# Kernel optimization log

Hardware: AMD Instinct MI355X
Metric: run time of the kernel (lower is better)

Reference implementation:

```python
"""Hybrid conditioned decoder trunk: DEPTH layers of (parallel-head-group token mixing + PEER channel mixing).

Inputs:
  x               (BATCH, SEQ, D_MODEL)  residual stream
  c               (BATCH, D_MODEL)       per-sequence conditioning vector
  rel_bias        (N_BUCKETS, N_Q_HEADS) T5 relative-position bias table, shared by all layers
  per-layer parameters stacked on a leading DEPTH axis (see setup_inputs)
Output:
  (BATCH, SEQ, D_MODEL)

Each layer:
  h   = RMSNorm(x) * (1 + scale1) + shift1                       (adaLN from c)
  P   = h @ W_in, columns split into head groups of three mixers:
        A: short gated conv      y = B * conv3(C * h_c)
        B: sliding-window GQA (window 128) + QK-norm + T5 bias + per-head sinks
        C: chunked spatial gating y = u * (tril(W_s) LN(v) + b) inside 128-position chunks
  x   = x + gate1 * (concat_g RMSNorm_g(y_g) @ W_out)
  h2  = RMSNorm(x) * (1 + scale2) + shift2
  x   = x + gate2 * PEER(h2)   (product-key retrieval over 128^2 single-neuron experts)
"""
import math
import jax, jax.numpy as jnp
from jax import lax
import numpy as np

D_MODEL = 1024
BATCH = 8
SEQ = 4096
DEPTH = 4

D_MIX = D_MODEL
HEAD_DIM = 64
N_Q_HEADS = 8
N_KV_HEADS = 2
GQA_GROUP = N_Q_HEADS // N_KV_HEADS
D_ATTN = N_Q_HEADS * HEAD_DIM
D_KV = N_KV_HEADS * HEAD_DIM
WINDOW = 128
ATT_BLOCK = 128
N_BUCKETS = 32
MAX_DISTANCE = 128
D_CONV = D_MIX // 4
CONV_WIDTH = 3
D_SGU = D_MIX // 4
SGU_GROUPS = 4
SGU_GROUP_DIM = D_SGU // SGU_GROUPS
SGU_CHUNK = 128
IN_SPLITS = (D_ATTN, D_KV, D_KV, D_CONV, D_CONV, D_CONV, D_SGU, D_SGU)
D_IN = D_ATTN + 2 * D_KV + 3 * D_CONV + 2 * D_SGU
PEER_HEADS = 8
PEER_TOPK = 16
N_KEYS = 128
N_EXPERTS = N_KEYS * N_KEYS
PEER_QDIM = 256
PEER_HALF = PEER_QDIM // 2
PEER_TOKEN_BLOCK = 128
EPS = 1e-6
NEG_INF = -1e30


def rms_norm(x, g):
    xf = x.astype(jnp.float32)
    y = xf * lax.rsqrt(jnp.mean(xf * xf, axis=-1, keepdims=True) + EPS)
    return (y * g.astype(jnp.float32)).astype(x.dtype)


def t5_causal_bucket(dist):
    max_exact = N_BUCKETS // 2
    d = jnp.maximum(dist, 0)
    log_ratio = jnp.log(jnp.maximum(d, 1).astype(jnp.float32) / max_exact) / math.log(MAX_DISTANCE / max_exact)
    large = max_exact + (log_ratio * (N_BUCKETS - max_exact)).astype(jnp.int32)
    large = jnp.minimum(large, N_BUCKETS - 1)
    return jnp.where(d < max_exact, d, large)


def sliding_window_attention(q, k, v, sink, rel_bias):
    B, S = q.shape[0], q.shape[1]
    nb = S // ATT_BLOCK
    qb = q.reshape(B, nb, ATT_BLOCK, N_KV_HEADS, GQA_GROUP, HEAD_DIM)
    kb = k.reshape(B, nb, ATT_BLOCK, N_KV_HEADS, HEAD_DIM)
    vb = v.reshape(B, nb, ATT_BLOCK, N_KV_HEADS, HEAD_DIM)

    def with_prev(t):
        prev = jnp.pad(t[:, :-1], ((0, 0), (1, 0), (0, 0), (0, 0), (0, 0)))
        return jnp.concatenate([prev, t], axis=2)

    kw, vw = with_prev(kb), with_prev(vb)
    logits = jnp.einsum('bnqkgd,bnskd->bnkgqs', qb, kw,
                        preferred_element_type=jnp.float32) * (HEAD_DIM ** -0.5)
    q_idx = jnp.arange(ATT_BLOCK)[:, None]
    s_idx = jnp.arange(2 * ATT_BLOCK)[None, :]
    dist = q_idx + ATT_BLOCK - s_idx
    in_window = (dist >= 0) & (dist < WINDOW)
    blk = jnp.arange(nb)[:, None, None]
    key_exists = (blk * ATT_BLOCK + s_idx[None] - ATT_BLOCK) >= 0
    mask = in_window[None] & key_exists
    bias = rel_bias.astype(jnp.float32)[t5_causal_bucket(dist)]
    bias = bias.transpose(2, 0, 1).reshape(N_KV_HEADS, GQA_GROUP, ATT_BLOCK, 2 * ATT_BLOCK)
    logits = jnp.where(mask[None, :, None, None], logits + bias, NEG_INF)
    sink_l = sink.astype(jnp.float32).reshape(1, 1, N_KV_HEADS, GQA_GROUP, 1, 1)
    m = jnp.maximum(jnp.max(logits, axis=-1, keepdims=True), sink_l)
    p = jnp.exp(logits - m)
    p = p / (jnp.sum(p, axis=-1, keepdims=True) + jnp.exp(sink_l - m))
    out = jnp.einsum('bnkgqs,bnskd->bnqkgd', p.astype(v.dtype), vw)
    return out.reshape(B, S, D_ATTN)


def short_conv_mixer(b_gate, c_gate, h, conv_w):
    S = h.shape[1]
    z = c_gate * h
    zp = jnp.pad(z, ((0, 0), (CONV_WIDTH - 1, 0), (0, 0)))
    conv = zp[:, 0:S] * conv_w[0]
    for j in range(1, CONV_WIDTH):
        conv = conv + zp[:, j:j + S] * conv_w[j]
    return b_gate * conv


def chunked_spatial_gating(u, v, w_s, b_s):
    B, S = u.shape[0], u.shape[1]
    nc = S // SGU_CHUNK
    vf = v.astype(jnp.float32).reshape(B, S, SGU_GROUPS, SGU_GROUP_DIM)
    mu = jnp.mean(vf, axis=-1, keepdims=True)
    var = jnp.mean(jnp.square(vf - mu), axis=-1, keepdims=True)
    vn = ((vf - mu) * lax.rsqrt(var + EPS)).astype(v.dtype)
    vn = vn.reshape(B, nc, SGU_CHUNK, SGU_GROUPS, SGU_GROUP_DIM)
    causal = jnp.tril(jnp.ones((SGU_CHUNK, SGU_CHUNK), dtype=w_s.dtype))
    w = w_s * causal[None]
    mixed = jnp.einsum('gts,bnsgc->bntgc', w, vn) + b_s.T[None, None, :, :, None]
    return u * mixed.reshape(B, S, D_SGU)


def peer_ffn(h, w_pq, sub_keys, expert_down, expert_up):
    B, S, D = h.shape
    tokens = h.reshape(-1, PEER_TOKEN_BLOCK, D)

    def block(t):
        T = t.shape[0]
        q = (t @ w_pq).reshape(T, PEER_HEADS, 2, PEER_HALF)
        s = jnp.einsum('thpk,hpnk->thpn', q, sub_keys, preferred_element_type=jnp.float32)
        top_s, top_i = lax.top_k(s, PEER_TOPK)
        cand_s = top_s[:, :, 0, :, None] + top_s[:, :, 1, None, :]
        cand_i = top_i[:, :, 0, :, None] * N_KEYS + top_i[:, :, 1, None, :]
        best_s, best_pos = lax.top_k(cand_s.reshape(T, PEER_HEADS, PEER_TOPK * PEER_TOPK), PEER_TOPK)
        experts = jnp.take_along_axis(cand_i.reshape(T, PEER_HEADS, PEER_TOPK * PEER_TOPK), best_pos, axis=-1)
        gate = jax.nn.softmax(best_s, axis=-1)
        u = expert_down[experts]
        act = jax.nn.gelu(jnp.einsum('td,thkd->thk', t, u, preferred_element_type=jnp.float32),
                          approximate=False)
        wgt = (gate * act).astype(t.dtype)
        vv = expert_up[experts]
        return jnp.einsum('thk,thkd->td', wgt, vv)

    return lax.map(block, tokens).reshape(B, S, D)


def hybrid_layer(x, c_act, rel_bias, w_ada, b_ada, norm1_g, norm2_g, w_in, q_norm_g, k_norm_g,
                 attn_sink, conv_w, sgu_w, sgu_b, out_norm_g, w_out, peer_wq, peer_sub_keys,
                 peer_down, peer_up):
    B, S = x.shape[0], x.shape[1]
    mod = (c_act @ w_ada + b_ada)[:, None, :]
    sh1, sc1, g1, sh2, sc2, g2 = jnp.split(mod, 6, axis=-1)
    h = rms_norm(x, norm1_g) * (1 + sc1) + sh1
    proj = h @ w_in
    split_pts = [int(i) for i in np.cumsum(IN_SPLITS)[:-1]]
    q, k, v, cb, cc, ch, su, sv = jnp.split(proj, split_pts, axis=-1)
    q = rms_norm(q.reshape(B, S, N_Q_HEADS, HEAD_DIM), q_norm_g)
    k = rms_norm(k.reshape(B, S, N_KV_HEADS, HEAD_DIM), k_norm_g)
    v = v.reshape(B, S, N_KV_HEADS, HEAD_DIM)
    y_attn = sliding_window_attention(q, k, v, attn_sink, rel_bias)
    y_conv = short_conv_mixer(cb, cc, ch, conv_w)
    y_sgu = chunked_spatial_gating(su, sv, sgu_w, sgu_b)
    ga, gc, gs = jnp.split(out_norm_g, [D_ATTN, D_ATTN + D_CONV])
    merged = jnp.concatenate([rms_norm(y_attn, ga), rms_norm(y_conv, gc), rms_norm(y_sgu, gs)], axis=-1)
    x = x + g1 * (merged @ w_out)
    h2 = rms_norm(x, norm2_g) * (1 + sc2) + sh2
    x = x + g2 * peer_ffn(h2, peer_wq, peer_sub_keys, peer_down, peer_up)
    return x


def setup_inputs(seed: int = 0) -> dict:
    key = jax.random.key(seed)
    ks = jax.random.split(key, 20)
    f32 = jnp.float32
    nrm = lambda k, shape, s: jax.random.normal(k, shape, f32) * s
    return {
        "x": nrm(ks[0], (BATCH, SEQ, D_MODEL), 1.0),
        "c": nrm(ks[1], (BATCH, D_MODEL), 1.0),
        "rel_bias": nrm(ks[2], (N_BUCKETS, N_Q_HEADS), 0.5),
        "w_ada": nrm(ks[3], (DEPTH, D_MODEL, 6 * D_MODEL), 0.5 * D_MODEL ** -0.5),
        "b_ada": nrm(ks[4], (DEPTH, 6 * D_MODEL), 0.02),
        "norm1_g": 1.0 + nrm(ks[5], (DEPTH, D_MODEL), 0.02),
        "norm2_g": 1.0 + nrm(ks[6], (DEPTH, D_MODEL), 0.02),
        "w_in": nrm(ks[7], (DEPTH, D_MODEL, D_IN), D_MODEL ** -0.5),
        "q_norm_g": 1.0 + nrm(ks[8], (DEPTH, HEAD_DIM), 0.02),
        "k_norm_g": 1.0 + nrm(ks[9], (DEPTH, HEAD_DIM), 0.02),
        "attn_sink": nrm(ks[10], (DEPTH, N_Q_HEADS), 0.5),
        "conv_w": nrm(ks[11], (DEPTH, CONV_WIDTH, D_CONV), CONV_WIDTH ** -0.5),
        "sgu_w": nrm(ks[12], (DEPTH, SGU_GROUPS, SGU_CHUNK, SGU_CHUNK), SGU_CHUNK ** -0.5),
        "sgu_b": 1.0 + nrm(ks[13], (DEPTH, SGU_GROUPS, SGU_CHUNK), 0.02),
        "out_norm_g": 1.0 + nrm(ks[14], (DEPTH, D_MIX), 0.02),
        "w_out": nrm(ks[15], (DEPTH, D_MIX, D_MODEL), D_MIX ** -0.5),
        "peer_wq": nrm(ks[16], (DEPTH, D_MODEL, PEER_HEADS * PEER_QDIM), D_MODEL ** -0.5),
        "peer_sub_keys": nrm(ks[17], (DEPTH, PEER_HEADS, 2, N_KEYS, PEER_HALF), PEER_HALF ** -0.5),
        "peer_down": nrm(ks[18], (DEPTH, N_EXPERTS, D_MODEL), D_MODEL ** -0.5),
        "peer_up": nrm(ks[19], (DEPTH, N_EXPERTS, D_MODEL), 0.5 * PEER_HEADS ** -0.5),
    }


def reference(x, c, rel_bias, w_ada, b_ada, norm1_g, norm2_g, w_in, q_norm_g, k_norm_g, attn_sink,
              conv_w, sgu_w, sgu_b, out_norm_g, w_out, peer_wq, peer_sub_keys, peer_down, peer_up):
    c_act = jax.nn.silu(c)
    for l in range(DEPTH):
        x = hybrid_layer(x, c_act, rel_bias, w_ada[l], b_ada[l], norm1_g[l], norm2_g[l], w_in[l],
                         q_norm_g[l], k_norm_g[l], attn_sink[l], conv_w[l], sgu_w[l], sgu_b[l],
                         out_norm_g[l], w_out[l], peer_wq[l], peer_sub_keys[l], peer_down[l], peer_up[l])
    return x
```

## Files before the change

kernel.hip:

```cpp
#include <hip/hip_runtime.h>
#include <cstdio>
#include <cstdint>
#include <hip/hip_cooperative_groups.h>
namespace cg = cooperative_groups;


namespace op {
#define DI __device__ __forceinline__
typedef unsigned short bf16_t;
typedef short bf16x8 __attribute__((ext_vector_type(8)));
typedef float f32x16 __attribute__((ext_vector_type(16)));
typedef float f32x2 __attribute__((ext_vector_type(2)));
typedef unsigned u32x4 __attribute__((ext_vector_type(4)));
typedef unsigned u32x2 __attribute__((ext_vector_type(2)));
typedef __bf16 bf16v2 __attribute__((ext_vector_type(2)));
constexpr int D = 1024, NB = 8, S = 4096, DEPTH = 4, T = NB * S, NTILE = T / 128;
constexpr float EPS = 1e-6f;
constexpr int PL_SEID = 0, PL_SWGT = 32768, PL_END = 98304, PL_RIDX = 98304;
constexpr int LDS_EPI = 32768, LDS_SSQ = 102400, LDS_RSTD1 = 110592, LDS_BIAS = 128 * 1024, LDS_BYTES = 132 * 1024;
constexpr int REP_GEMM = 1, REP_ROUTE = 1, REP_MIX = 1, REP_NORM = 1, REP_P0 = 1;
#define MFMA32(a, b, c) __builtin_amdgcn_mfma_f32_32x32x16_bf16((a), (b), (c), 0, 0, 0)

DI unsigned pk2(float lo, float hi) { f32x2 v = {lo, hi}; return __builtin_bit_cast(unsigned, __builtin_convertvector(v, bf16v2)); }
DI int opaque_v(int x) { asm volatile("" : "+v"(x)); return x; }
DI int opaque_s(int x) { asm volatile("" : "+s"(x)); return x; }
DI int crow(int reg, int hh) { return (reg & 3) + 8 * (reg >> 2) + 4 * hh; }
template <int CTRL> DI float dppf(float v) { return __int_as_float(__builtin_amdgcn_update_dpp(0, __float_as_int(v), CTRL, 0xf, 0xf, true)); }
template <int CTRL> DI int dppi(int v) { return __builtin_amdgcn_update_dpp(0, v, CTRL, 0xf, 0xf, true); }
DI float red16_sum(float v) { v += dppf<0xB1>(v); v += dppf<0x4E>(v); v += dppf<0x141>(v); v += dppf<0x140>(v); return v; }
DI float red16_max(float v) { v = fmaxf(v, dppf<0xB1>(v)); v = fmaxf(v, dppf<0x4E>(v)); v = fmaxf(v, dppf<0x141>(v)); v = fmaxf(v, dppf<0x140>(v)); return v; }
DI float x16_sum(float v) { auto s = __builtin_amdgcn_permlane16_swap(__float_as_uint(v), __float_as_uint(v), false, false); return __uint_as_float(s[0]) + __uint_as_float(s[1]); }
DI float x32_sum(float v) { auto s = __builtin_amdgcn_permlane32_swap(__float_as_uint(v), __float_as_uint(v), false, false); return __uint_as_float(s[0]) + __uint_as_float(s[1]); }
DI float x16_max(float v) { auto s = __builtin_amdgcn_permlane16_swap(__float_as_uint(v), __float_as_uint(v), false, false); return fmaxf(__uint_as_float(s[0]), __uint_as_float(s[1])); }
DI float x32_max(float v) { auto s = __builtin_amdgcn_permlane32_swap(__float_as_uint(v), __float_as_uint(v), false, false); return fmaxf(__uint_as_float(s[0]), __uint_as_float(s[1])); }
DI float red32_sum(float v) { return x16_sum(red16_sum(v)); }
DI float wave_sum(float v) { return x32_sum(x16_sum(red16_sum(v))); }
DI float wave_max(float v) { return x32_max(x16_max(red16_max(v))); }

DI int col_perm(int npos, int mode) {
    if (mode == 1 && npos >= 1024 && npos < 1536) { const int q = npos - 1024, w = q >> 6, nb = (q >> 5) & 1, r = q & 31; return (nb ? 1280 : 1024) + 32 * w + r; }
    return npos;
}
DI void conv_wfrag_item(const float* __restrict__ W, int N, int KB, bf16_t* __restrict__ WF, int gid, int mode) {
    const int l = gid & 63, kb = (gid >> 6) % KB, nbt = (gid >> 6) / KB, r = l & 31, hh = l >> 5;
    const int n = col_perm(nbt * 32 + r, mode);
    const float* p = W + (size_t)(kb * 16 + 8 * hh) * N + n;
    float v[8];
#pragma unroll
    for (int j = 0; j < 8; ++j) v[j] = p[(size_t)j * N];
    u32x4 o; o.x = pk2(v[0], v[1]); o.y = pk2(v[2], v[3]); o.z = pk2(v[4], v[5]); o.w = pk2(v[6], v[7]);
    *(u32x4*)(WF + (size_t)gid * 8) = o;
}

DI void norm_to_frag(const float* __restrict__ x, const float* __restrict__ g, const float* __restrict__ sh, const float* __restrict__ sc, bf16_t* __restrict__ hA, float* rstd_lds, int tile, int tid, bool have_rstd) {
    tid = opaque_v(tid); tile = opaque_s(tile);
    const int w = tid >> 6, lane = tid & 63;
    float cg[16], cs[16], ch[16];
#pragma unroll
    for (int j = 0; j < 2; ++j)
#pragma unroll
        for (int q = 0; q < 2; ++q) {
            const int c = 512 * j + 8 * lane + 4 * q;
            const float4 a = *(const float4*)(g + c), b = *(const float4*)(sc + c), d = *(const float4*)(sh + c);
            cg[8 * j + 4 * q] = a.x * (1.f + b.x); cg[8 * j + 4 * q + 1] = a.y * (1.f + b.y); cg[8 * j + 4 * q + 2] = a.z * (1.f + b.z); cg[8 * j + 4 * q + 3] = a.w * (1.f + b.w);
            ch[8 * j + 4 * q] = d.x; ch[8 * j + 4 * q + 1] = d.y; ch[8 * j + 4 * q + 2] = d.z; ch[8 * j + 4 * q + 3] = d.w;
            cs[8 * j + 4 * q] = 0.f; cs[8 * j + 4 * q + 1] = 0.f; cs[8 * j + 4 * q + 2] = 0.f; cs[8 * j + 4 * q + 3] = 0.f;
        }
    (void)cs;
#pragma unroll 8
    for (int rr = 0; rr < 16; ++rr) {
        const int row = w * 16 + rr;
        const float* xr = x + ((size_t)tile * 128 + row) * D + 8 * lane;
        float v[16];
#pragma unroll
        for (int j = 0; j < 2; ++j)
#pragma unroll
            for (int q = 0; q < 2; ++q) { const float4 a = *(const float4*)(xr + 512 * j + 4 * q); v[8 * j + 4 * q] = a.x; v[8 * j + 4 * q + 1] = a.y; v[8 * j + 4 * q + 2] = a.z; v[8 * j + 4 * q + 3] = a.w; }
        float r;
        if (have_rstd) r = rstd_lds[row];
        else {
            float ss = 0.f;
#pragma unroll
            for (int e = 0; e < 16; ++e) ss += v[e] * v[e];
            r = rsqrtf(wave_sum(ss) * (1.f / D) + EPS);
        }
        bf16_t* orow = hA + ((size_t)tile * 128 + row) * D + 8 * lane;
#pragma unroll
        for (int j = 0; j < 2; ++j) {
            u32x4 o;
            o.x = pk2(v[8 * j] * r * cg[8 * j] + ch[8 * j], v[8 * j + 1] * r * cg[8 * j + 1] + ch[8 * j + 1]);
            o.y = pk2(v[8 * j + 2] * r * cg[8 * j + 2] + ch[8 * j + 2], v[8 * j + 3] * r * cg[8 * j + 3] + ch[8 * j + 3]);
            o.z = pk2(v[8 * j + 4] * r * cg[8 * j + 4] + ch[8 * j + 4], v[8 * j + 5] * r * cg[8 * j + 5] + ch[8 * j + 5]);
            o.w = pk2(v[8 * j + 6] * r * cg[8 * j + 6] + ch[8 * j + 6], v[8 * j + 7] * r * cg[8 * j + 7] + ch[8 * j + 7]);
            *(u32x4*)(orow + 512 * j) = o;
        }
    }
}

template <int ORIENT>
DI void kloop(f32x16 (&acc)[4][2], const bf16_t* __restrict__ At, const bf16_t* __restrict__ W0, const bf16_t* __restrict__ W1, char* lds, int tid, int lane) {
    tid = opaque_v(tid); lane = opaque_v(lane);
#pragma unroll
    for (int mb = 0; mb < 4; ++mb)
#pragma unroll
        for (int nb = 0; nb < 2; ++nb)
#pragma unroll
            for (int i = 0; i < 16; ++i) acc[mb][nb][i] = 0.f;
    {
    const int c8_ = (tid >> 3) & 7, rowA_ = (tid >> 6) * 8 + (tid & 7);
    const u32x4* Ag = (const u32x4*)(At + (unsigned)(rowA_ * 1024 + c8_ * 8));
    const int ldsA_ = ((((c8_ >> 1) * 4 + (rowA_ >> 5)) * 64) + (rowA_ & 31) + 32 * (c8_ & 1)) * 16;
    const u32x4* W0g = (const u32x4*)W0 + lane;
    const u32x4* W1g = (const u32x4*)W1 + lane;
    u32x4 wq[4][2], arA[2], arB[2];
    arA[0] = Ag[0]; arA[1] = Ag[8192]; arB[0] = Ag[8]; arB[1] = Ag[8 + 8192];
#pragma unroll
    for (int kk = 0; kk < 4; ++kk) { wq[kk][0] = W0g[kk * 64]; wq[kk][1] = W1g[kk * 64]; }
    *(u32x4*)(lds + ldsA_) = arA[0]; *(u32x4*)(lds + ldsA_ + 2048) = arA[1];
    __syncthreads();
#define KL_ITER(KC, ARL, ARS) do { \
        char* cur = lds + ((KC) & 1) * 16384; \
        char* nxt = lds + (((KC) + 1) & 1) * 16384; \
        const int kn = (KC) < 15 ? (KC) + 1 : 15, k2 = (KC) < 14 ? (KC) + 2 : 15; \
        if ((KC) < 14) { ARL[0] = Ag[k2 * 8]; ARL[1] = Ag[k2 * 8 + 8192]; } \
        __builtin_amdgcn_sched_barrier(0); \
        bf16x8 afr[2][4]; \
        _Pragma("unroll") for (int mb = 0; mb < 4; ++mb) afr[0][mb] = *(const bf16x8*)(cur + ((0 * 4 + mb) * 64 + lane) * 16); \
        _Pragma("unroll") for (int kk = 0; kk < 4; ++kk) { \
            if (kk < 3) { _Pragma("unroll") for (int mb = 0; mb < 4; ++mb) afr[(kk + 1) & 1][mb] = *(const bf16x8*)(cur + (((kk + 1) * 4 + mb) * 64 + lane) * 16); } \
            _Pragma("unroll") for (int mb = 0; mb < 4; ++mb) \
                _Pragma("unroll") for (int nb = 0; nb < 2; ++nb) { \
                    const bf16x8 wf = __builtin_bit_cast(bf16x8, wq[kk][nb]); \
                    if (ORIENT == 0) acc[mb][nb] = MFMA32(afr[kk & 1][mb], wf, acc[mb][nb]); \
                    else acc[mb][nb] = MFMA32(wf, afr[kk & 1][mb], acc[mb][nb]); \
                } \
            if ((KC) < 15) { wq[kk][0] = W0g[(kn * 4 + kk) * 64]; wq[kk][1] = W1g[(kn * 4 + kk) * 64]; } \
            __builtin_amdgcn_sched_barrier(0); \
        } \
        if ((KC) < 15) { *(u32x4*)(nxt + ldsA_) = ARS[0]; *(u32x4*)(nxt + ldsA_ + 2048) = ARS[1]; } \
        __syncthreads(); \
    } while (0)
    for (int kc = 0; kc < 16; kc += 2) { KL_ITER(kc, arA, arB); KL_ITER(kc + 1, arB, arA); }
#undef KL_ITER
    }
}

DI void epi_f32row(const f32x16 (&acc)[4][2], float* __restrict__ C, int tile, int col0, int lane) {
    lane = opaque_v(lane);
    const int r5 = lane & 31, hh = lane >> 5;
    const unsigned boff = (unsigned)((tile * 128 + 4 * hh) * 2048 + col0 + r5);
#pragma unroll
    for (int mb = 0; mb < 4; ++mb)
#pragma unroll
        for (int nb = 0; nb < 2; ++nb)
#pragma unroll
            for (int i = 0; i < 16; ++i)
                C[boff + (unsigned)((mb * 32 + (i & 3) + 8 * (i >> 2)) * 2048 + nb * 32)] = acc[mb][nb][i];
}
DI void epi_resid(const f32x16 (&acc)[4][2], const float* __restrict__ xin, float* __restrict__ xout, const float* __restrict__ gate_b, float* T  , float* ssq  , int tile, int col0, int lane) {
    lane = opaque_v(lane);
    const int r5 = lane & 31, hh = lane >> 5, rq = lane >> 4, c4 = (lane & 15) * 4;
    const float4 gv = *(const float4*)(gate_b + col0 + c4);
#pragma unroll
    for (int mb = 0; mb < 4; ++mb) {
#pragma unroll
        for (int nb = 0; nb < 2; ++nb)
#pragma unroll
            for (int i = 0; i < 16; ++i) T[((i & 3) + 8 * (i >> 2) + 4 * hh) * 68 + nb * 32 + r5] = acc[mb][nb][i];
        asm volatile("s_waitcnt lgkmcnt(0)" ::: "memory");
#pragma unroll
        for (int j = 0; j < 8; ++j) {
            const int row = rq + 4 * j;
            const float4 v = *(const float4*)(T + row * 68 + c4);
            const unsigned o = (unsigned)((tile * 128 + mb * 32 + row) * D + col0 + c4);
            float4 xv = *(const float4*)(xin + o);
            xv.x += gv.x * v.x; xv.y += gv.y * v.y; xv.z += gv.z * v.z; xv.w += gv.w * v.w;
            *(float4*)(xout + o) = xv;
            float ss = xv.x * xv.x + xv.y * xv.y + xv.z * xv.z + xv.w * xv.w;
            ss = red16_sum(ss);
            if ((lane & 15) == 0) ssq[mb * 32 + row] = ss;
        }
        asm volatile("s_waitcnt lgkmcnt(0)" ::: "memory");
    }
}

DI void epi_qpf(const f32x16 (&acc)[4][2], bf16_t* __restrict__ QPF, int tile, int ft0, int lane) {
    lane = opaque_v(lane);
#pragma unroll
    for (int nb = 0; nb < 2; ++nb)
#pragma unroll
        for (int s = 0; s < 2; ++s)
#pragma unroll
            for (int mb = 0; mb < 4; ++mb) {
                const f32x16& a = acc[mb][nb];
                u32x4 o; o.x = pk2(a[8 * s], a[8 * s + 1]); o.y = pk2(a[8 * s + 2], a[8 * s + 3]); o.z = pk2(a[8 * s + 4], a[8 * s + 5]); o.w = pk2(a[8 * s + 6], a[8 * s + 7]);
                *(u32x4*)(QPF + ((unsigned)((((tile * 64 + ft0 + nb) * 2 + s) * 4 + mb) * 64 + lane)) * 8) = o;
            }
}

DI void conv_keys_item(const float* __restrict__ K, bf16_t* __restrict__ KF, int gid) {
    const int lane = gid & 63, s = (gid >> 6) & 1, nbl = (gid >> 7) & 3, nt = (gid >> 9) & 3, hp = gid >> 11;
    const int r = lane & 31, hh = lane >> 5;
    const float* p = K + ((size_t)hp * 128 + nt * 32 + r) * 128 + nbl * 32 + 16 * s + 4 * hh;
    const float4 a = *(const float4*)p, b = *(const float4*)(p + 8);
    u32x4 o; o.x = pk2(a.x, a.y); o.y = pk2(a.z, a.w); o.z = pk2(b.x, b.y); o.w = pk2(b.z, b.w);
    *(u32x4*)(KF + (size_t)gid * 8) = o;
}

DI void conv_table_row(const float* __restrict__ src, unsigned char* __restrict__ dst, float* __restrict__ sc, int lane, bool as_int4) {
    const float4* p = (const float4*)src + lane * 4;
    float4 v[4];
    float m = 0.f;
#pragma unroll
    for (int j = 0; j < 4; ++j) { v[j] = p[j]; m = fmaxf(m, fmaxf(fmaxf(fabsf(v[j].x), fabsf(v[j].y)), fmaxf(fabsf(v[j].z), fabsf(v[j].w)))); }
    m = wave_max(m);
    float scale = m > 0.f ? m * (1.f / 6.f) : 1.f;
    if (as_int4) {
        float ss = 0.f;
#pragma unroll
        for (int j = 0; j < 4; ++j) ss += v[j].x * v[j].x + v[j].y * v[j].y + v[j].z * v[j].z + v[j].w * v[j].w;
        ss = wave_sum(ss);
        const float sg = sqrtf(ss * (1.f / 1024.f));
        scale = fmaxf(sg * (1.f / 2.8f), m * (1.f / 16.f));
        if (!(scale > 0.f)) scale = 1.f;
    }
    const float inv = 1.f / scale;
    u32x2 o;
    unsigned* op = (unsigned*)&o;
#pragma unroll
    for (int j = 0; j < 2; ++j) {
        const float f[8] = {v[2 * j].x, v[2 * j].y, v[2 * j].z, v[2 * j].w, v[2 * j + 1].x, v[2 * j + 1].y, v[2 * j + 1].z, v[2 * j + 1].w};
        unsigned wv = 0;
        if (as_int4) {
#pragma unroll
            for (int e = 0; e < 8; ++e) { int q = __float2int_rn(f[e] * inv); q = q < -7 ? -7 : (q > 7 ? 7 : q); wv |= ((unsigned)q & 15u) << (4 * e); }
        } else {
            wv = __builtin_amdgcn_cvt_scalef32_pk_fp4_f32(wv, f[0] * inv, f[1] * inv, 1.0f, 0);
            wv = __builtin_amdgcn_cvt_scalef32_pk_fp4_f32(wv, f[2] * inv, f[3] * inv, 1.0f, 1);
            wv = __builtin_amdgcn_cvt_scalef32_pk_fp4_f32(wv, f[4] * inv, f[5] * inv, 1.0f, 2);
            wv = __builtin_amdgcn_cvt_scalef32_pk_fp4_f32(wv, f[6] * inv, f[7] * inv, 1.0f, 3);
        }
        op[j] = wv;
    }
    *(u32x2*)(dst + lane * 8) = o;
    if (lane == 0) *sc = scale;
}

DI void ce_desc(int& a, int& b) { const int mx = a > b ? a : b, mn = a > b ? b : a; a = mx; b = mn; }
DI void sort16_desc(int (&v)[16]) {
#pragma unroll
    for (int k = 2; k <= 16; k <<= 1)
#pragma unroll
        for (int j = k >> 1; j > 0; j >>= 1)
#pragma unroll
            for (int i = 0; i < 16; ++i) {
                const int l = i ^ j;
                if (l > i) { if ((i & k) == 0) ce_desc(v[i], v[l]); else ce_desc(v[l], v[i]); }
            }
}
DI void bitonic_merge16_desc(int (&v)[16]) {
#pragma unroll
    for (int j = 8; j > 0; j >>= 1)
#pragma unroll
        for (int i = 0; i < 16; ++i) { const int l = i ^ j; if (l > i) ce_desc(v[i], v[l]); }
}
DI void merge_top16(int (&a)[16], const int (&b)[16]) {
#pragma unroll
    for (int i = 0; i < 16; ++i) a[i] = a[i] > b[15 - i] ? a[i] : b[15 - i];
    bitonic_merge16_desc(a);
}
DI int f2ord(float f) { int b = __float_as_int(f); return b ^ ((b >> 31) & 0x7fffffff); }
DI float ord2f(int k) { return __int_as_float(k ^ ((k >> 31) & 0x7fffffff)); }

DI void route_tile(const bf16_t* __restrict__ QPF, const bf16_t* __restrict__ KF, char* lds_lists, unsigned char* lds_idx  , int tile, int tid) {
    tid = opaque_v(tid); tile = opaque_s(tile);
    const int lane = tid & 63, w = __builtin_amdgcn_readfirstlane(tid >> 6);
    const int r5 = lane & 31, hh = lane >> 5;
    unsigned char* myidx = lds_idx + w * 1024;
    for (int task = w; task < 32; task += 8) {
        const int h = task >> 2, tt = task & 3;
        f32x16 acc[2][4];
#pragma unroll
        for (int p = 0; p < 2; ++p)
#pragma unroll
            for (int nt = 0; nt < 4; ++nt)
#pragma unroll
                for (int i = 0; i < 16; ++i) acc[p][nt][i] = 0.f;
        {
            bf16x8 bq[3], ak[3][4];
#define ROUTE_LOAD(buf, step) do { const int p_ = (step) >> 3, ks_ = (step) & 7; \
                bq[buf] = *(const bf16x8*)(QPF + ((unsigned)((((tile * 64 + h * 8 + p_ * 4 + (ks_ >> 1)) * 2 + (ks_ & 1)) * 4 + tt) * 64 + lane)) * 8); \
                _Pragma("unroll") for (int nt = 0; nt < 4; ++nt) ak[buf][nt] = *(const bf16x8*)(KF + ((unsigned)(((((h * 2 + p_) * 4 + nt) * 8 + ks_) * 64) + lane)) * 8); } while (0)
            ROUTE_LOAD(0, 0);
            ROUTE_LOAD(1, 1);
#pragma unroll
            for (int step = 0; step < 16; ++step) {
                if (step < 14) ROUTE_LOAD((step + 2) % 3, step + 2);
#pragma unroll
                for (int nt = 0; nt < 4; ++nt) acc[step >> 3][nt] = MFMA32(ak[step % 3][nt], bq[step % 3], acc[step >> 3][nt]);
                __builtin_amdgcn_sched_barrier(0);
            }
#undef ROUTE_LOAD
        }
        int g[8][16];
#pragma unroll
        for (int nt = 0; nt < 4; ++nt)
#pragma unroll
            for (int i = 0; i < 16; ++i) {
                const unsigned a = __float_as_uint(acc[0][nt][i]), b = __float_as_uint(acc[1][nt][i]);
                auto sw = __builtin_amdgcn_permlane32_swap(a, b, false, false);
                const int n0 = nt * 32 + (i & 3) + 8 * (i >> 2);
                g[nt * 2 + (i >> 3)][i & 7] = (f2ord(__uint_as_float(sw[0])) & ~127) | n0;
                g[nt * 2 + (i >> 3)][8 + (i & 7)] = (f2ord(__uint_as_float(sw[1])) & ~127) | (n0 + 4);
            }
#pragma unroll
        for (int q = 0; q < 8; ++q) sort16_desc(g[q]);
        merge_top16(g[0], g[1]); merge_top16(g[2], g[3]); merge_top16(g[4], g[5]); merge_top16(g[6], g[7]);
        merge_top16(g[0], g[2]); merge_top16(g[4], g[6]);
        merge_top16(g[0], g[4]);
        {
            u32x4 pk;
            unsigned* pp = (unsigned*)&pk;
#pragma unroll
            for (int q = 0; q < 4; ++q) pp[q] = (unsigned)(g[0][4 * q] & 127) | ((unsigned)(g[0][4 * q + 1] & 127) << 8) | ((unsigned)(g[0][4 * q + 2] & 127) << 16) | ((unsigned)(g[0][4 * q + 3] & 127) << 24);
            *(u32x4*)(myidx + lane * 16) = pk;
        }
        float f0[16], f1[16];
#pragma unroll
        for (int i = 0; i < 16; ++i) {
            const unsigned a = (unsigned)g[0][i], b = a;
            auto sw = __builtin_amdgcn_permlane32_swap(a, b, false, false);
            f0[i] = ord2f((int)sw[0] & ~127); f1[i] = ord2f((int)sw[1] & ~127);
        }
        int c0[16], c1[16], c2[16], c3[16];
#pragma unroll
        for (int j = 0; j < 16; ++j) c0[j] = (f2ord(f0[0] + f1[j]) & ~255) | j;
#pragma unroll
        for (int i = 1; i < 16; ++i) c1[i - 1] = (f2ord(f0[i] + f1[0]) & ~255) | (i << 4);
        c1[15] = (int)0x80000000;
#define CK(i, j) ((f2ord(f0[i] + f1[j]) & ~255) | ((i) << 4) | (j))
        c2[0] = CK(1, 1); c2[1] = CK(1, 2); c2[2] = CK(1, 3); c2[3] = CK(1, 4); c2[4] = CK(1, 5); c2[5] = CK(1, 6); c2[6] = CK(1, 7);
        c2[7] = CK(2, 1); c2[8] = CK(2, 2); c2[9] = CK(2, 3); c2[10] = CK(2, 4);
        c2[11] = CK(3, 1); c2[12] = CK(3, 2); c2[13] = CK(3, 3);
        c2[14] = CK(4, 1); c2[15] = CK(4, 2);
        c3[0] = CK(5, 1); c3[1] = CK(6, 1); c3[2] = CK(7, 1);
#undef CK
#pragma unroll
        for (int q = 3; q < 16; ++q) c3[q] = (int)0x80000000;
        sort16_desc(c2);
        ce_desc(c3[0], c3[1]); ce_desc(c3[1], c3[2]); ce_desc(c3[0], c3[1]);
        merge_top16(c0, c1); merge_top16(c2, c3); merge_top16(c0, c2);
        float bs[16], den = 0.f;
#pragma unroll
        for (int i = 0; i < 16; ++i) { bs[i] = __expf(ord2f(c0[i] & ~255) - ord2f(c0[0] & ~255)); den += bs[i]; }
        const float rden = 1.f / den;
        asm volatile("s_waitcnt lgkmcnt(0)" ::: "memory");
#pragma unroll
        for (int q = 0; q < 8; ++q) {
            const int key = (int)__builtin_amdgcn_permlane32_swap((unsigned)c0[q], (unsigned)c0[8 + q], false, false)[0];
            const float gv = __uint_as_float(__builtin_amdgcn_permlane32_swap(__float_as_uint(bs[q]), __float_as_uint(bs[8 + q]), false, false)[0]) * rden;
            const int i = (key >> 4) & 15, j = key & 15;
            const int e = (int)myidx[r5 * 16 + i] * 128 + (int)myidx[(32 + r5) * 16 + j];
            const int tokl = tt * 32 + r5;
            ((unsigned short*)(lds_lists + PL_SEID))[tokl * 128 + h * 16 + 8 * hh + q] = (unsigned short)e;
            ((float*)(lds_lists + PL_SWGT))[tokl * 128 + h * 16 + 8 * hh + q] = gv;
        }
        asm volatile("s_waitcnt lgkmcnt(0)" ::: "memory");
    }
}

DI void unpack_h2(const bf16_t* __restrict__ hA, int t, int lane, f32x2 (&hv)[8]) {
    const int tile = t >> 7, row = t & 127, mb = row >> 5, r5 = row & 31;
    const bf16_t* hp = hA + ((unsigned)(((tile * 64 + lane) * 4 + mb) * 64 + r5)) * 8;
    const u32x4 ha = *(const u32x4*)hp, hb = *(const u32x4*)(hp + 32 * 8);
    const unsigned hw[8] = {ha.x, ha.y, ha.z, ha.w, hb.x, hb.y, hb.z, hb.w};
#pragma unroll
    for (int q = 0; q < 8; ++q) { hv[q].x = __uint_as_float(hw[q] << 16); hv[q].y = __uint_as_float(hw[q] & 0xffff0000u); }
}
typedef _Float16 h16x2 __attribute__((ext_vector_type(2)));
DI h16x2 fp4h(unsigned w, int sel) {
    return sel == 0 ? __builtin_amdgcn_cvt_scalef32_pk_f16_fp4(w, 1.0f, 0) : sel == 1 ? __builtin_amdgcn_cvt_scalef32_pk_f16_fp4(w, 1.0f, 1)
         : sel == 2 ? __builtin_amdgcn_cvt_scalef32_pk_f16_fp4(w, 1.0f, 2) : __builtin_amdgcn_cvt_scalef32_pk_f16_fp4(w, 1.0f, 3);
}
DI unsigned rowoff_lo(unsigned pr, unsigned k512, unsigned lane8) { unsigned r; asm("v_mad_u32_u16 %0, %1, %2, %3" : "=v"(r) : "v"(pr), "s"(k512), "v"(lane8)); return r; }
DI unsigned rowoff_hi(unsigned pr, unsigned k512, unsigned lane8) { unsigned r; asm("v_mad_u32_u16 %0, %1, %2, %3 op_sel:[1,0,0,0]" : "=v"(r) : "v"(pr), "s"(k512), "v"(lane8)); return r; }
DI int dot8z(int a, int b) { int r; asm("v_dot8_i32_i4 %0, %1, %2, 0" : "=v"(r) : "v"(a), "v"(b)); return r; }
DI void stage_token(const int* __restrict__ ridx, const float* __restrict__ rgate, char* lds, int t, int tloc, int lane) {
    lane = opaque_v(lane); t = opaque_s(t);
    unsigned short* seid = (unsigned short*)(lds + PL_SEID) + tloc * 128;
    float* swgt = (float*)(lds + PL_SWGT) + tloc * 128;
    seid[lane] = (unsigned short)ridx[(unsigned)(t * 128 + lane)]; seid[64 + lane] = (unsigned short)ridx[(unsigned)(t * 128 + 64 + lane)];
    swgt[lane] = rgate[(unsigned)(t * 128 + lane)]; swgt[64 + lane] = rgate[(unsigned)(t * 128 + 64 + lane)];
}
DI void peer_down_wave(const bf16_t* __restrict__ hA, char* lds, const unsigned char* __restrict__ TBd, const float* __restrict__ SC, int tile, int w, int lane) {
    lane = opaque_v(lane);
    const int half = lane >> 5;
    const unsigned lane16 = (unsigned)(lane & 31) * 16u;
    const int cb = (lane & 31) * 32 + half * 16;
    const int myu = 2 * (((lane >> 4) & 1) * 4 + ((lane >> 3) & 1) * 2 + ((lane >> 2) & 1)) + half;
    const unsigned short* seid = (const unsigned short*)(lds + PL_SEID) + w * 16 * 128;
    float* swgt = (float*)(lds + PL_SWGT) + w * 16 * 128;
    u32x4 haN, hbN;
    { const bf16_t* hp0 = hA + (unsigned)((tile * 128 + w * 16) * 1024 + cb); haN = *(const u32x4*)hp0; hbN = *(const u32x4*)(hp0 + 8); }
    u32x4 R[2][8];
    unsigned IDN[8];
#define DOWN_IDS(P_) do { _Pragma("unroll") for (int u_ = 0; u_ < 8; ++u_) IDN[u_] = seid[(P_) + 2 * u_ + half]; } while (0)
#define DOWN_LOADS(buf) do { _Pragma("unroll") for (int u_ = 0; u_ < 8; ++u_) R[buf][u_] = *(const u32x4*)(TBd + (IDN[u_] * 512u + lane16)); } while (0)
    DOWN_IDS(0); DOWN_LOADS(0); DOWN_IDS(16);
#pragma unroll 1
    for (int tl = 0; tl < 16; ++tl) {
        const int t = tile * 128 + w * 16 + tl;
        float* gp = swgt + tl * 128;
        const u32x4 ha = haN, hb = hbN;
        const int tn = tl < 15 ? tl + 1 : tl;
        const int pa_ = tl * 128 + (lane & 3) * 32 + myu;
        const f32x2 scA = *(const f32x2*)(SC + (unsigned)seid[pa_] * 2u), scB = *(const f32x2*)(SC + (unsigned)seid[pa_ + 16] * 2u);
        int rs[8];
        { const bf16_t* hp = hA + (unsigned)((t - tl + tn) * 1024 + cb); haN = *(const u32x4*)hp; hbN = *(const u32x4*)(hp + 8); }
        unsigned hhi[4], hlo[4];
        float hscale;
        {
            const unsigned hw[8] = {ha.x, ha.y, ha.z, ha.w, hb.x, hb.y, hb.z, hb.w};
            float hf[16];
            float m = 0.f;
#pragma unroll
            for (int q = 0; q < 8; ++q) { hf[2 * q] = __uint_as_float(hw[q] << 16); hf[2 * q + 1] = __uint_as_float(hw[q] & 0xffff0000u); m = fmaxf(m, fmaxf(fabsf(hf[2 * q]), fabsf(hf[2 * q + 1]))); }
            m = wave_max(m);
            hscale = m > 0.f ? m * (1.f / 119.f) : 1.f;
            const float inv = 1.f / hscale;
            unsigned qh[2] = {0u, 0u}, ql[2] = {0u, 0u};
#pragma unroll
            for (int e = 0; e < 16; ++e) {
                const int hq = __float2int_rn(hf[e] * inv);
                const int lo = ((hq + 8) & 15) - 8, hi = (hq - lo) >> 4;
                ql[e >> 3] |= ((unsigned)lo & 15u) << (4 * (e & 7));
                qh[e >> 3] |= ((unsigned)hi & 15u) << (4 * (e & 7));
            }
#pragma unroll
            for (int q = 0; q < 2; ++q) {
                auto sh_ = __builtin_amdgcn_permlane32_swap(qh[q], qh[q], false, false); hhi[q] = sh_[0]; hhi[2 + q] = sh_[1];
                auto sl_ = __builtin_amdgcn_permlane32_swap(ql[q], ql[q], false, false); hlo[q] = sl_[0]; hlo[2 + q] = sl_[1];
            }
        }
#pragma unroll
        for (int bt = 0; bt < 8; ++bt) {
            const int cur = bt & 1, nxt = cur ^ 1;
// ... 698 lines not shown
```

Measured before the change: 4.073 ms.

## Triple-buffer A tiles in GEMM k-loop with mid-iteration barrier

```diff
diff --git a/kernel.hip b/kernel.hip
--- a/kernel.hip
+++ b/kernel.hip
@@ -116,18 +116,19 @@
     arA[0] = Ag[0]; arA[1] = Ag[8192]; arB[0] = Ag[8]; arB[1] = Ag[8 + 8192];
 #pragma unroll
     for (int kk = 0; kk < 4; ++kk) { wq[kk][0] = W0g[kk * 64]; wq[kk][1] = W1g[kk * 64]; }
-    *(u32x4*)(lds + ldsA_) = arA[0]; *(u32x4*)(lds + ldsA_ + 2048) = arA[1];
+    char* b0 = lds; char* b1 = lds + 16384; char* b2 = lds + 32768;
+    *(u32x4*)(b0 + ldsA_) = arA[0]; *(u32x4*)(b0 + ldsA_ + 2048) = arA[1];
+    *(u32x4*)(b1 + ldsA_) = arB[0]; *(u32x4*)(b1 + ldsA_ + 2048) = arB[1];
+    arA[0] = Ag[2 * 8]; arA[1] = Ag[2 * 8 + 8192]; arB[0] = Ag[3 * 8]; arB[1] = Ag[3 * 8 + 8192];
     __syncthreads();
-#define KL_ITER(KC, ARL, ARS) do { \
-        char* cur = lds + ((KC) & 1) * 16384; \
-        char* nxt = lds + (((KC) + 1) & 1) * 16384; \
-        const int kn = (KC) < 15 ? (KC) + 1 : 15, k2 = (KC) < 14 ? (KC) + 2 : 15; \
-        if ((KC) < 14) { ARL[0] = Ag[k2 * 8]; ARL[1] = Ag[k2 * 8 + 8192]; } \
-        __builtin_amdgcn_sched_barrier(0); \
-        bf16x8 afr[2][4]; \
-        _Pragma("unroll") for (int mb = 0; mb < 4; ++mb) afr[0][mb] = *(const bf16x8*)(cur + ((0 * 4 + mb) * 64 + lane) * 16); \
+    bf16x8 afr[2][4];
+#pragma unroll
+    for (int mb = 0; mb < 4; ++mb) afr[0][mb] = *(const bf16x8*)(b0 + ((0 * 4 + mb) * 64 + lane) * 16);
+#define KL_ITER(KC, ARS) do { \
+        const int kn = (KC) < 15 ? (KC) + 1 : 15, k4 = (KC) < 12 ? (KC) + 4 : 15; \
         _Pragma("unroll") for (int kk = 0; kk < 4; ++kk) { \
-            if (kk < 3) { _Pragma("unroll") for (int mb = 0; mb < 4; ++mb) afr[(kk + 1) & 1][mb] = *(const bf16x8*)(cur + (((kk + 1) * 4 + mb) * 64 + lane) * 16); } \
+            if (kk < 3) { _Pragma("unroll") for (int mb = 0; mb < 4; ++mb) afr[(kk + 1) & 1][mb] = *(const bf16x8*)(b0 + (((kk + 1) * 4 + mb) * 64 + lane) * 16); } \
+            else { _Pragma("unroll") for (int mb = 0; mb < 4; ++mb) afr[0][mb] = *(const bf16x8*)(b1 + ((0 * 4 + mb) * 64 + lane) * 16); }        \
             _Pragma("unroll") for (int mb = 0; mb < 4; ++mb) \
                 _Pragma("unroll") for (int nb = 0; nb < 2; ++nb) { \
                     const bf16x8 wf = __builtin_bit_cast(bf16x8, wq[kk][nb]); \
@@ -135,13 +136,18 @@
                     else acc[mb][nb] = MFMA32(wf, afr[kk & 1][mb], acc[mb][nb]); \
                 } \
             if ((KC) < 15) { wq[kk][0] = W0g[(kn * 4 + kk) * 64]; wq[kk][1] = W1g[(kn * 4 + kk) * 64]; } \
+            if (kk == 1) { \
+                __syncthreads(); \
+                if ((KC) < 14) { *(u32x4*)(b2 + ldsA_) = ARS[0]; *(u32x4*)(b2 + ldsA_ + 2048) = ARS[1]; } \
+                if ((KC) < 12) { ARS[0] = Ag[k4 * 8]; ARS[1] = Ag[k4 * 8 + 8192]; } \
+            } \
             __builtin_amdgcn_sched_barrier(0); \
         } \
-        if ((KC) < 15) { *(u32x4*)(nxt + ldsA_) = ARS[0]; *(u32x4*)(nxt + ldsA_ + 2048) = ARS[1]; } \
-        __syncthreads(); \
+        { char* t_ = b0; b0 = b1; b1 = b2; b2 = t_; } \
     } while (0)
-    for (int kc = 0; kc < 16; kc += 2) { KL_ITER(kc, arA, arB); KL_ITER(kc + 1, arB, arA); }
+    for (int kc = 0; kc < 16; kc += 2) { KL_ITER(kc, arA); KL_ITER(kc + 1, arB); }
 #undef KL_ITER
+    __syncthreads();
     }
 }
 
```

Result: no change. 4.043 ms (median of 2 runs) (-0.7%).
